# Kernel optimization log

Measured on AMD Instinct MI355X. Metric: run time of the kernel, lower is better.

## Reference

```python
import math
import jax, jax.numpy as jnp
from jax import lax
import numpy as np

D_MODEL = 1024
BATCH = 8
SEQ = 8192
DEPTH = 2

GRID_W = 64
CTX_LEN = 256
N_BRANCH = 3
BRANCH_W = 1024
Q_BLOCK = 128
EPS = 1e-6
ROPE_BASE = 10000.0
NEG_INF = -1e30

MLA_HEADS = 8
MLA_NOPE = 64
MLA_ROPE = 32
MLA_V = 128
MLA_Q_RANK = 384
MLA_KV_RANK = 256

DIFF_HEADS = 8
DIFF_HD = 64
DIFF_V = 2 * DIFF_HD

SWA_HEADS = 16
SWA_KV_HEADS = 4
SWA_GROUP = SWA_HEADS // SWA_KV_HEADS
SWA_HD = 64
WINDOW = 128

IN_SPLITS = (MLA_Q_RANK, MLA_KV_RANK, MLA_ROPE,
             DIFF_HEADS * 2 * DIFF_HD, DIFF_HEADS * 2 * DIFF_HD, DIFF_HEADS * DIFF_V,
             SWA_HEADS * SWA_HD, SWA_KV_HEADS * SWA_HD, SWA_KV_HEADS * SWA_HD,
             N_BRANCH * BRANCH_W, N_BRANCH * D_MODEL)
D_IN = sum(IN_SPLITS)


def rms_norm(x, g):
    xf = x.astype(jnp.float32)
    y = xf * lax.rsqrt(jnp.mean(xf * xf, axis=-1, keepdims=True) + EPS)
    return (y * g.astype(jnp.float32)).astype(x.dtype)


def split_cols(p):
    idx = np.cumsum(np.array(IN_SPLITS))[:-1].tolist()
    return jnp.split(p, idx, axis=-1)


def axial_rope_tables(row, col, rot_dim):
    n_freq = rot_dim // 4
    inv_freq = ROPE_BASE ** (-jnp.arange(n_freq, dtype=jnp.float32) / n_freq)
    ang = jnp.concatenate([row.astype(jnp.float32)[:, None] * inv_freq,
                           col.astype(jnp.float32)[:, None] * inv_freq], axis=-1)
    return jnp.cos(ang), jnp.sin(ang)


def apply_rope(x, cos, sin):
    half = x.shape[-1] // 2
    x1, x2 = x[..., :half], x[..., half:]
    cs = cos[:, None, :].astype(x.dtype)
    sn = sin[:, None, :].astype(x.dtype)
    return jnp.concatenate([x1 * cs - x2 * sn, x2 * cs + x1 * sn], axis=-1)


def sweep_query_blocks(fn, *qs):
    b, n = qs[0].shape[:2]
    nb = n // Q_BLOCK
    blocked = tuple(jnp.moveaxis(q.reshape(b, nb, Q_BLOCK, *q.shape[2:]), 1, 0) for q in qs)
    out = lax.map(lambda args: fn(*args), (jnp.arange(nb),) + blocked)
    out = jnp.moveaxis(out, 0, 1)
    return out.reshape(b, n, *out.shape[3:])


def dense_attend(q, k, v):
    s = jnp.einsum('bqhd,bkhd->bhqk', q * (q.shape[-1] ** -0.5), k)
    p = jax.nn.softmax(s.astype(jnp.float32), axis=-1).astype(v.dtype)
    return jnp.einsum('bhqk,bkhd->bqhd', p, v)


def diff_attend(q, k, v, lam):
    s = jnp.einsum('bqhmd,bkhmd->bhmqk', q * (DIFF_HD ** -0.5), k)
    p = jax.nn.softmax(s.astype(jnp.float32), axis=-1)
    a = (p[:, :, 0] - lam * p[:, :, 1]).astype(v.dtype)
    return jnp.einsum('bhqk,bkhd->bqhd', a, v)


def diff_post(o, subln, lam_init):
    b, n = o.shape[:2]
    return (rms_norm(o, subln) * (1.0 - lam_init)).reshape(b, n, DIFF_HEADS * DIFF_V)


def sink_softmax(sink, parts):
    b, h, g, q = parts[0].shape[:4]
    sk = jnp.broadcast_to(sink.astype(jnp.float32).reshape(1, h, g, 1, 1), (b, h, g, q, 1))
    p = jax.nn.softmax(jnp.concatenate([sk] + [s.astype(jnp.float32) for s in parts], axis=-1), axis=-1)
    out, off = [], 1
    for s in parts:
        out.append(p[..., off:off + s.shape[-1]])
        off += s.shape[-1]
    return out


def mla_heads(qc, kvc, kr, q_norm, w_uq, kv_norm, w_ukv, rope):
    b, n = qc.shape[:2]
    q = (rms_norm(qc, q_norm) @ w_uq).reshape(b, n, MLA_HEADS, MLA_NOPE + MLA_ROPE)
    kv = (rms_norm(kvc, kv_norm) @ w_ukv).reshape(b, n, MLA_HEADS, MLA_NOPE + MLA_V)
    q_nope, q_rot = q[..., :MLA_NOPE], q[..., MLA_NOPE:]
    k_nope, v = kv[..., :MLA_NOPE], kv[..., MLA_NOPE:]
    k_rot = kr[:, :, None, :]
    if rope is not None:
        q_rot = apply_rope(q_rot, *rope)
        k_rot = apply_rope(k_rot, *rope)
    k_rot = jnp.broadcast_to(k_rot, (b, n, MLA_HEADS, MLA_ROPE))
    return (jnp.concatenate([q_nope, q_rot], axis=-1), jnp.concatenate([k_nope, k_rot], axis=-1), v)


def diff_heads(q, k, v, rope):
    b, n = q.shape[:2]
    q = q.reshape(b, n, 2 * DIFF_HEADS, DIFF_HD)
    k = k.reshape(b, n, 2 * DIFF_HEADS, DIFF_HD)
    if rope is not None:
        q = apply_rope(q, *rope)
        k = apply_rope(k, *rope)
    return (q.reshape(b, n, DIFF_HEADS, 2, DIFF_HD), k.reshape(b, n, DIFF_HEADS, 2, DIFF_HD),
            v.reshape(b, n, DIFF_HEADS, DIFF_V))


def swa_heads(q, k, v, rope):
    b, n = q.shape[:2]
    q = q.reshape(b, n, SWA_HEADS, SWA_HD)
    k = k.reshape(b, n, SWA_KV_HEADS, SWA_HD)
    v = v.reshape(b, n, SWA_KV_HEADS, SWA_HD)
    if rope is not None:
        q = apply_rope(q, *rope)
        k = apply_rope(k, *rope)
    return q, k, v


def swa_latent(q, k, v, k_ctx, v_ctx, sink):
    b, n_seq = q.shape[:2]
    span = Q_BLOCK + 2 * WINDOW
    pad = ((0, 0), (WINDOW, WINDOW), (0, 0), (0, 0))
    kp, vp = jnp.pad(k, pad), jnp.pad(v, pad)

    def block(i, qb):
        start = i * Q_BLOCK
        kb = lax.dynamic_slice_in_dim(kp, start, span, axis=1)
        vb = lax.dynamic_slice_in_dim(vp, start, span, axis=1)
        qpos = start + jnp.arange(Q_BLOCK)
        kpos = start - WINDOW + jnp.arange(span)
        mask = (jnp.abs(qpos[:, None] - kpos[None, :]) <= WINDOW) & (kpos >= 0)[None, :] & (kpos < n_seq)[None, :]
        qg = qb.reshape(b, Q_BLOCK, SWA_KV_HEADS, SWA_GROUP, SWA_HD) * (SWA_HD ** -0.5)
        s_loc = jnp.where(mask, jnp.einsum('bqhgd,bkhd->bhgqk', qg, kb).astype(jnp.float32), NEG_INF)
        s_ctx = jnp.einsum('bqhgd,bkhd->bhgqk', qg, k_ctx)
        p_ctx, p_loc = sink_softmax(sink, (s_ctx, s_loc))
        o = (jnp.einsum('bhgqk,bkhd->bqhgd', p_ctx.astype(v.dtype), v_ctx)
             + jnp.einsum('bhgqk,bkhd->bqhgd', p_loc.astype(v.dtype), vb))
        return o.reshape(b, Q_BLOCK, SWA_HEADS * SWA_HD)

    return sweep_query_blocks(block, q)


def swa_context(q, k, v, sink):
    b, n = q.shape[:2]
    qg = q.reshape(b, n, SWA_KV_HEADS, SWA_GROUP, SWA_HD) * (SWA_HD ** -0.5)
    (p,) = sink_softmax(sink, (jnp.einsum('bqhgd,bkhd->bhgqk', qg, k),))
    o = jnp.einsum('bhgqk,bkhd->bqhgd', p.astype(v.dtype), v)
    return o.reshape(b, n, SWA_HEADS * SWA_HD)


def merge_branches(ys, z, gm, w_branch, w_out):
    terms = []
    for r, y in enumerate(ys):
        zr = z[..., r * BRANCH_W:(r + 1) * BRANCH_W]
        gr = gm[..., r * D_MODEL:(r + 1) * D_MODEL]
        terms.append(jax.nn.sigmoid(gr) * ((y * jax.nn.silu(zr)) @ w_branch[r]))
    return (terms[0] + terms[1] + terms[2]) @ w_out


def hybrid_layer(x, ctx, mod_lat, mod_ctx, rope_mla, rope_hd, norm_g, w_in,
                 mla_q_norm, mla_w_uq, mla_kv_norm, mla_w_ukv,
                 lam, lam_init, diff_subln, swa_sink, w_branch, w_out, need_ctx):
    shift, scale, gate = jnp.split(mod_lat[:, None, :], 3, axis=-1)
    shift_c, scale_c, gate_c = jnp.split(mod_ctx, 3, axis=-1)
    h_lat = rms_norm(x, norm_g) * (1.0 + scale) + shift
    h_ctx = rms_norm(ctx, norm_g) * (1.0 + scale_c) + shift_c
    qc_l, kvc_l, kr_l, dq_l, dk_l, dv_l, sq_l, sk_l, sv_l, z_l, gm_l = split_cols(h_lat @ w_in)
    qc_c, kvc_c, kr_c, dq_c, dk_c, dv_c, sq_c, sk_c, sv_c, z_c, gm_c = split_cols(h_ctx @ w_in)

    mq_l, mk_l, mv_l = mla_heads(qc_l, kvc_l, kr_l, mla_q_norm, mla_w_uq, mla_kv_norm, mla_w_ukv, rope_mla)
    mq_c, mk_c, mv_c = mla_heads(qc_c, kvc_c, kr_c, mla_q_norm, mla_w_uq, mla_kv_norm, mla_w_ukv, None)
    mk_all = jnp.concatenate([mk_c, mk_l], axis=1)
    mv_all = jnp.concatenate([mv_c, mv_l], axis=1)
    b, n = x.shape[:2]
    ya_l = sweep_query_blocks(lambda i, qb: dense_attend(qb, mk_all, mv_all), mq_l).reshape(b, n, BRANCH_W)

    dq_l, dk_l, dv_l = diff_heads(dq_l, dk_l, dv_l, rope_hd)
    dq_c, dk_c, dv_c = diff_heads(dq_c, dk_c, dv_c, None)
    dk_all = jnp.concatenate([dk_c, dk_l], axis=1)
    dv_all = jnp.concatenate([dv_c, dv_l], axis=1)
    yb_l = diff_post(sweep_query_blocks(lambda i, qb: diff_attend(qb, dk_all, dv_all, lam), dq_l),
                     diff_subln, lam_init)

    sq_l, sk_l, sv_l = swa_heads(sq_l, sk_l, sv_l, rope_hd)
    sq_c, sk_c, sv_c = swa_heads(sq_c, sk_c, sv_c, None)
    yc_l = swa_latent(sq_l, sk_l, sv_l, sk_c, sv_c, swa_sink)

    x = x + gate * merge_branches((ya_l, yb_l, yc_l), z_l, gm_l, w_branch, w_out)

    if need_ctx:
        bc, nc = ctx.shape[:2]
        ya_c = dense_attend(mq_c, mk_c, mv_c).reshape(bc, nc, BRANCH_W)
        yb_c = diff_post(diff_attend(dq_c, dk_c, dv_c, lam), diff_subln, lam_init)
        yc_c = swa_context(sq_c, sk_c, sv_c, swa_sink)
        ctx = ctx + gate_c * merge_branches((ya_c, yb_c, yc_c), z_c, gm_c, w_branch, w_out)
    return x, ctx


def setup_inputs(seed: int = 0) -> dict:
    key = jax.random.key(seed)
    ks = jax.random.split(key, 22)
    f32 = jnp.float32

    def nrm(k, shape, s):
        return jax.random.normal(k, shape, f32) * s

    L = DEPTH
    return {
        'x': nrm(ks[0], (BATCH, SEQ, D_MODEL), 1.0),
        'c': nrm(ks[1], (BATCH, D_MODEL), 1.0),
        'ctx': nrm(ks[2], (BATCH, CTX_LEN, D_MODEL), 1.0),
        'c_ctx': nrm(ks[3], (D_MODEL,), 1.0),
        'w_mod': nrm(ks[4], (L, D_MODEL, 3 * D_MODEL), D_MODEL ** -0.5),
        'b_mod': nrm(ks[5], (L, 3 * D_MODEL), 0.01),
        'norm_g': 1.0 + nrm(ks[6], (L, D_MODEL), 0.02),
        'w_in': nrm(ks[7], (L, D_MODEL, D_IN), D_MODEL ** -0.5),
        'mla_q_norm': 1.0 + nrm(ks[8], (L, MLA_Q_RANK), 0.02),
        'mla_w_uq': nrm(ks[9], (L, MLA_Q_RANK, MLA_HEADS * (MLA_NOPE + MLA_ROPE)), MLA_Q_RANK ** -0.5),
        'mla_kv_norm': 1.0 + nrm(ks[10], (L, MLA_KV_RANK), 0.02),
        'mla_w_ukv': nrm(ks[11], (L, MLA_KV_RANK, MLA_HEADS * (MLA_NOPE + MLA_V)), MLA_KV_RANK ** -0.5),
        'diff_lq1': nrm(ks[12], (L, DIFF_HD), 0.1),
        'diff_lk1': nrm(ks[13], (L, DIFF_HD), 0.1),
        'diff_lq2': nrm(ks[14], (L, DIFF_HD), 0.1),
        'diff_lk2': nrm(ks[15], (L, DIFF_HD), 0.1),
        'diff_subln': 1.0 + nrm(ks[16], (L, DIFF_V), 0.02),
        'swa_sink': nrm(ks[17], (L, SWA_HEADS), 0.5),
        'w_branch': nrm(ks[18], (L, N_BRANCH, BRANCH_W, D_MODEL), BRANCH_W ** -0.5),
        'w_out': nrm(ks[19], (L, D_MODEL, D_MODEL), D_MODEL ** -0.5),
        'final_norm': 1.0 + nrm(ks[20], (D_MODEL,), 0.02),
    }


def reference(x, c, ctx, c_ctx, w_mod, b_mod, norm_g, w_in, mla_q_norm, mla_w_uq, mla_kv_norm, mla_w_ukv,
              diff_lq1, diff_lk1, diff_lq2, diff_lk2, diff_subln, swa_sink, w_branch, w_out, final_norm):
    n_lat = x.shape[1]
    ROWS = n_lat // GRID_W
# ... rest of the reference not shown
```

## Files before the change

### kernel.hip

```cpp
#include <hip/hip_runtime.h>
#include <hip/hip_cooperative_groups.h>
#include <cstdio>
#include <cstdint>
namespace cg = cooperative_groups;

#define DI __device__ __forceinline__
#define LAS __attribute__((address_space(3)))
__device__ __forceinline__ int tid_l() { int t = threadIdx.x; asm volatile("" : "+v"(t)); return t; }
__device__ __forceinline__ int bid_l() { int b = blockIdx.x; asm volatile("" : "+s"(b)); return b; }
__device__ __forceinline__ int lnd(int x) { asm volatile("" : "+s"(x)); return x; }
__device__ __forceinline__ int grd_l() { int g = gridDim.x; asm volatile("" : "+s"(g)); return g; }
typedef unsigned short bf16_t;
typedef short bf16x8 __attribute__((ext_vector_type(8)));
typedef short s16x4 __attribute__((ext_vector_type(4)));
typedef float f32x4 __attribute__((ext_vector_type(4)));
typedef float f32x16 __attribute__((ext_vector_type(16)));
typedef unsigned u32x4 __attribute__((ext_vector_type(4)));
typedef unsigned u32x2 __attribute__((ext_vector_type(2)));

constexpr int DM = 1024, NBATCH = 8, SEQ = 8192, CTX = 256, RB = CTX + SEQ;
constexpr int GB = 2, NGRP = NBATCH / GB, R = GB * RB;
constexpr int NP = 11520;
constexpr int C_QC = 0, C_KVC = 384, C_KR = 640, C_DQ = 768, C_DK = 1792, C_DV = 2816, C_SQ = 3840, C_SK = 4864, C_SV = 5120, C_Z = 5376, C_GM = 8448;
constexpr int D_IN = 11424;
// ... 194 lines not shown
#undef PG8_SCHED
}
}
struct EpiIn {
    static constexpr bool PERM = true, AFTER_DRAIN = false;
    unsigned char* ws;
    DI void operator()(const f32x4 (&acc)[2][2][4][2], const pg8::Unit& u, int wr, int wc, int fr, int fq) const {
        bf16_t* P = (bf16_t*)(ws + WS_P); const float* cosH = (const float*)(ws + WS_COSH); const float* sinH = (const float*)(ws + WS_SINH); const float* cosM = (const float*)(ws + WS_COSM); const float* sinM = (const float*)(ws + WS_SINM);
        const int pn = u.pn; const bool ctxt = (u.pm % 33) == 0;
        int mode = 0; float sc = 1.f;
        if ((pn >= 3 && pn <= 10) || (pn >= 15 && pn <= 19)) mode = 1;
        if (pn == 2) mode = 2;
        if ((pn >= 3 && pn <= 6) || (pn >= 15 && pn <= 18)) sc = QS64;
        if (ctxt) mode = 0;
        const int rowt = u.pm * 256 + wr * 64 + fr, colb = pn * 256 + wc * 32 + 8 * fq;
#pragma unroll
        for (int ai = 0; ai < 2; ++ai)
#pragma unroll
            for (int m = 0; m < 4; ++m) {
                const int row = rowt + ai * 128 + m * 16; const int pos = (row % RB) - CTX;
                bf16_t* rowp = P + (size_t)row * NP;
#pragma unroll
                for (int bj = 0; bj < 2; ++bj) {
                    const int col0 = colb + bj * 128;
                    f32x4 v0 = acc[ai][bj][m][0], v1 = acc[ai][bj][m][1];
                    if (pn <= 2) {
                        float s8 = (v0[0] * v0[0] + v0[1] * v0[1]) + (v0[2] * v0[2] + v0[3] * v0[3]) + (v1[0] * v1[0] + v1[1] * v1[1]) + (v1[2] * v1[2] + v1[3] * v1[3]);
                        s8 += __shfl_xor(s8, 16); s8 += __shfl_xor(s8, 32);
                        const int slice = pn * 8 + bj * 4 + wc;
                        if (fq == 0 && slice < 20) ((float*)(ws + WS_PART))[(size_t)row * 20 + slice] = s8;
                    }
                    if (mode == 1) { const int p0 = (col0 & 63) >> 1; const f32x4 cs = *(const f32x4*)(cosH + (size_t)pos * 32 + p0), sn = *(const f32x4*)(sinH + (size_t)pos * 32 + p0); rope8(v0, v1, cs, sn); }
                    else if (mode == 2 && col0 >= C_KR && col0 < C_KR + 32) { const int p0 = (col0 - C_KR) >> 1; const f32x4 cs = *(const f32x4*)(cosM + (size_t)pos * 16 + p0), sn = *(const f32x4*)(sinM + (size_t)pos * 16 + p0); rope8(v0, v1, cs, sn); }
                    v0 = v0 * sc; v1 = v1 * sc;
                    const u32x4 w8 = pack8(v0, v1);
                    *(u32x4*)(rowp + col0) = w8;
                    if (pn == 2 && col0 >= C_KR && col0 < C_KR + 32) {
                        bf16_t* km = (bf16_t*)(ws + WS_KM) + (size_t)row * 768 + 64 + (col0 - C_KR);
#pragma unroll
                        for (int h = 0; h < 8; ++h) *(u32x4*)(km + h * 96) = w8;
                    }
                }
            }
    }
};
struct EpiQ {
    static constexpr bool PERM = true, AFTER_DRAIN = false;
    unsigned char* ws;
    DI void operator()(const f32x4 (&acc)[2][2][4][2], const pg8::Unit& u, int wr, int wc, int fr, int fq) const {
        bf16_t* QM = (bf16_t*)(ws + WS_QM); const float* cosM = (const float*)(ws + WS_COSM); const float* sinM = (const float*)(ws + WS_SINM);
        const bool ctxt = (u.pm % 33) == 0;
        const int rowt = u.pm * 256 + wr * 64 + fr, colb = u.pn * 256 + wc * 32 + 8 * fq;
#pragma unroll
        for (int ai = 0; ai < 2; ++ai)
#pragma unroll
            for (int m = 0; m < 4; ++m) {
                const int row = rowt + ai * 128 + m * 16; const int pos = (row % RB) - CTX;
                const float* pr = (const float*)(ws + WS_PART) + (size_t)row * 20;
                const f32x4 q0 = *(const f32x4*)pr, q1 = *(const f32x4*)(pr + 4), q2 = *(const f32x4*)(pr + 8);
                const float rq = QS96 / sqrtf((((q0[0] + q0[1]) + (q0[2] + q0[3])) + ((q1[0] + q1[1]) + (q1[2] + q1[3])) + ((q2[0] + q2[1]) + (q2[2] + q2[3]))) * (1.0f / 384.0f) + EPS);
#pragma unroll
                for (int bj = 0; bj < 2; ++bj) {
                    const int col0 = colb + bj * 128, within = col0 % 96;
                    f32x4 v0 = acc[ai][bj][m][0], v1 = acc[ai][bj][m][1];
                    if (!ctxt && within >= 64) { const int p0 = (within - 64) >> 1; const f32x4 cs = *(const f32x4*)(cosM + (size_t)pos * 16 + p0), sn = *(const f32x4*)(sinM + (size_t)pos * 16 + p0); rope8(v0, v1, cs, sn); }
                    v0 = v0 * rq; v1 = v1 * rq;
                    *(u32x4*)(QM + (size_t)row * 768 + col0) = pack8(v0, v1);
                }
                asm volatile("" ::: "memory");
            }
    }
};
struct EpiKV {
    static constexpr bool PERM = true, AFTER_DRAIN = false;
    unsigned char* ws;
    DI void operator()(const f32x4 (&acc)[2][2][4][2], const pg8::Unit& u, int wr, int wc, int fr, int fq) const {
        bf16_t* KM = (bf16_t*)(ws + WS_KM); bf16_t* VM = (bf16_t*)(ws + WS_VM);
        const int rowt = u.pm * 256 + wr * 64 + fr, colb = u.pn * 256 + wc * 32 + 8 * fq;
#pragma unroll
        for (int ai = 0; ai < 2; ++ai)
#pragma unroll
            for (int m = 0; m < 4; ++m) {
                const int row = rowt + ai * 128 + m * 16;
                const float* pr = (const float*)(ws + WS_PART) + (size_t)row * 20 + 12;
                const f32x4 k0 = *(const f32x4*)pr, k1 = *(const f32x4*)(pr + 4);
                const float rkv = 1.0f / sqrtf((((k0[0] + k0[1]) + (k0[2] + k0[3])) + ((k1[0] + k1[1]) + (k1[2] + k1[3]))) * (1.0f / 256.0f) + EPS);
#pragma unroll
                for (int bj = 0; bj < 2; ++bj) {
                    const int col0 = colb + bj * 128;
                    bf16_t* dst = (col0 < 512) ? KM + (size_t)row * 768 + (col0 >> 6) * 96 + (col0 & 63) : VM + (size_t)row * 1024 + (col0 - 512);
                    *(u32x4*)dst = pack8(acc[ai][bj][m][0] * rkv, acc[ai][bj][m][1] * rkv);
                }
                asm volatile("" ::: "memory");
            }
    }
};
template <bool DRYE> struct EpiBrT {
    static constexpr bool PERM = true, AFTER_DRAIN = false;
    unsigned char* ws;
    DI void operator()(const f32x4 (&acc)[2][2][4][2], const pg8::Unit& u, int wr, int wc, int fr, int fq) const {
        bf16_t* P = (bf16_t*)(ws + WS_P);
        unsigned chk = 0u;
        const int rowt = u.pm * 256 + wr * 64 + fr, colb = u.pn * 256 + wc * 32 + 8 * fq;
#pragma unroll
        for (int ai = 0; ai < 2; ++ai)
#pragma unroll
            for (int m = 0; m < 4; ++m) {
                const int row = rowt + ai * 128 + m * 16;
#pragma unroll
                for (int bj = 0; bj < 2; ++bj) {
                    bf16_t* p = P + (size_t)row * NP + C_GM + colb + bj * 128;
                    const u32x4 g = *(const u32x4*)p;
                    f32x4 v0 = acc[ai][bj][m][0], v1 = acc[ai][bj][m][1];
                    v0[0] *= sigm_f(bflo(g.x)); v0[1] *= sigm_f(bfhi(g.x)); v0[2] *= sigm_f(bflo(g.y)); v0[3] *= sigm_f(bfhi(g.y));
                    v1[0] *= sigm_f(bflo(g.z)); v1[1] *= sigm_f(bfhi(g.z)); v1[2] *= sigm_f(bflo(g.w)); v1[3] *= sigm_f(bfhi(g.w));
                    { const u32x4 w_ = pack8(v0, v1); if (!DRYE) *(u32x4*)p = w_; else chk ^= w_.x ^ w_.y ^ w_.z ^ w_.w; }
                }
            }
        if (DRYE && chk == 0x12345678u) *(unsigned*)P = chk;
    }
};
template <bool DRYE> struct EpiOutT {
    static constexpr bool PERM = true, AFTER_DRAIN = false;
    int l, g; const float* xsrc; float* xdst; const float* ctxsrc; unsigned char* ws;
    DI void operator()(const f32x4 (&acc)[2][2][4][2], const pg8::Unit& u, int wr, int wc, int fr, int fq) const {
        float* ctxdst = (float*)(ws + WS_CTX); const float* mod = (const float*)(ws + WS_MOD) + (size_t)l * 9 * 3072;
        const int pmb = u.pm % 33, b = g * GB + u.pm / 33; const bool ctxt = pmb == 0;
        if (ctxt && l != 0) return;
        const float* gate = mod + (size_t)(ctxt ? 8 : b) * 3072 + 2048;
        const int colb = u.pn * 256 + wc * 32 + 8 * fq;
#pragma unroll
        for (int ai = 0; ai < 2; ++ai)
#pragma unroll
            for (int m = 0; m < 4; ++m) {
                const int j = pmb * 256 + ai * 128 + wr * 64 + m * 16 + fr;
                const size_t idx = ctxt ? ((size_t)b * CTX + j) * DM : ((size_t)b * SEQ + (j - CTX)) * DM;
                const float* s = (ctxt ? ctxsrc : xsrc) + idx; float* d = (ctxt ? ctxdst : xdst) + idx;
#pragma unroll
                for (int bj = 0; bj < 2; ++bj) {
                    const int col0 = colb + bj * 128;
                    const f32x4 g0 = *(const f32x4*)(gate + col0), g1 = *(const f32x4*)(gate + col0 + 4);
                    const f32x4 x0 = *(const f32x4*)(s + col0), x1 = *(const f32x4*)(s + col0 + 4);
                    if (!DRYE || x0[0] == 12345.678f) { *(f32x4*)(d + col0) = x0 + g0 * acc[ai][bj][m][0];
                    *(f32x4*)(d + col0 + 4) = x1 + g1 * acc[ai][bj][m][1]; }
                }
            }
    }
};

#define MFMA32(a, b, c) __builtin_amdgcn_mfma_f32_32x32x16_bf16((a), (b), (c), 0, 0, 0)
DI s16x4 tr16(const LAS unsigned char* p) { typedef short v4i16_t __attribute__((ext_vector_type(4))); return __builtin_bit_cast(s16x4, __builtin_amdgcn_ds_read_tr16_b64_v4i16((LAS v4i16_t*)p)); }
constexpr int AT_KOFF = 0, AT_KBUFMAX = 13312, AT_VOFF = 3 * AT_KBUFMAX, AT_VBUFMAX = 20480, AT_SOFF = AT_VOFF + 3 * AT_VBUFMAX, AT_QOFF = AT_SOFF + 1024;
static_assert(AT_QOFF + 8 * 6144 <= LDS_BYTES, "attention LDS map");
#ifndef AT_NOPF
#define AT_NOPF 1
#endif
#ifndef AT_IGLP
#define AT_IGLP -1
#endif
#ifndef AT_QLMIN
#define AT_QLMIN 64
#endif
#ifndef AT_PVKS
#define AT_PVKS 1
#endif
#ifndef AT_SGB
#define AT_SGB 0
#endif
#ifndef AT_PV8
#define AT_PV8 1
#endif
#ifndef AT_NOSBAR
#define AT_NOSBAR 1
#endif
#if AT_NOSBAR
#define SBAR() do {} while (0)
#else
#define SBAR() __builtin_amdgcn_sched_barrier(0)
#endif
#ifndef PROBE_MODE
#define PROBE_MODE 0
#endif
#ifndef DRY_SEL
#define DRY_SEL 7
#endif
#ifndef AT_QL
#define AT_QL 1
#endif
#ifndef AT_SB
#define AT_SB 0
#endif
template <int DQK, bool QL>
DI void at_qkt(f32x16& p0, f32x16& p1, const LAS unsigned char* kb, const bf16x8* qf, const LAS unsigned char* qb) {
    constexpr int KSTR = DQK + 8;
#pragma unroll
    for (int r = 0; r < 16; ++r) { p0[r] = 0.f; p1[r] = 0.f; }
#pragma unroll
    for (int ds = 0; ds < DQK / 16; ++ds) {
        const bf16x8 k0 = *(const LAS bf16x8*)(kb + ds * 32), k1 = *(const LAS bf16x8*)(kb + 32 * (KSTR * 2) + ds * 32);
        bf16x8 q; if (QL) q = *(const LAS bf16x8*)(qb + ds * 1024); else q = qf[ds];
        p0 = MFMA32(k0, q, p0); p1 = MFMA32(k1, q, p1);
        if (AT_SB && DQK > 64 && (ds & 1)) __builtin_amdgcn_sched_barrier(0x7f); }
}
DI void at_mask(f32x16& p0, f32x16& p1, int dk) {
#pragma unroll
    for (int r = 0; r < 16; ++r) { const int d = dk + (r & 3) + 8 * (r >> 2);
        if (d > 128 || d < -128) p0[r] = NEGBIG;
        if (d + 32 > 128 || d + 32 < -128) p1[r] = NEGBIG; }
}
DI void at_psm(f32x16& p0, f32x16& p1, float& mrun, float& alpha) {
    float ma = fmaxf(fmaxf(p0[0], p0[1]), p0[2]), mb = fmaxf(fmaxf(p1[0], p1[1]), p1[2]);
    ma = fmaxf(fmaxf(ma, p0[3]), p1[3]);
#pragma unroll
    for (int r = 4; r < 16; r += 2) { ma = fmaxf(fmaxf(ma, p0[r]), p0[r + 1]); mb = fmaxf(fmaxf(mb, p1[r]), p1[r + 1]); }
    float mx = fmaxf(ma, mb);
    { auto rr = __builtin_amdgcn_permlane32_swap(__float_as_uint(mx), __float_as_uint(mx), false, false); mx = fmaxf(__uint_as_float(rr[0]), __uint_as_float(rr[1])); }
    const bool keep = __all(mx - mrun <= THR);
    const float mn = keep ? mrun : fmaxf(mrun, mx); alpha = __builtin_amdgcn_exp2f(mrun - mn); mrun = mn;
#pragma unroll
    for (int r = 0; r < 16; ++r) { p0[r] -= mrun; p1[r] -= mrun; }
#pragma unroll
    for (int r = 0; r < 16; ++r) p0[r] = __builtin_amdgcn_exp2f(p0[r]);
}
DI void at_fsm(f32x16& p0, f32x16& p1, float alpha, float& lrun, bf16x8* pa) {
#pragma unroll
    for (int r = 0; r < 16; ++r) p1[r] = __builtin_amdgcn_exp2f(p1[r]);
    float ps = 0.f;
#pragma unroll
    for (int r = 0; r < 16; ++r) ps += p0[r] + p1[r];
    lrun = lrun * alpha + ps;
    u32x4 w;
    w.x = pk2(p0[0], p0[1]); w.y = pk2(p0[2], p0[3]); w.z = pk2(p0[4], p0[5]); w.w = pk2(p0[6], p0[7]); pa[0] = __builtin_bit_cast(bf16x8, w);
    w.x = pk2(p0[8], p0[9]); w.y = pk2(p0[10], p0[11]); w.z = pk2(p0[12], p0[13]); w.w = pk2(p0[14], p0[15]); pa[1] = __builtin_bit_cast(bf16x8, w);
    w.x = pk2(p1[0], p1[1]); w.y = pk2(p1[2], p1[3]); w.z = pk2(p1[4], p1[5]); w.w = pk2(p1[6], p1[7]); pa[2] = __builtin_bit_cast(bf16x8, w);
    w.x = pk2(p1[8], p1[9]); w.y = pk2(p1[10], p1[11]); w.z = pk2(p1[12], p1[13]); w.w = pk2(p1[14], p1[15]); pa[3] = __builtin_bit_cast(bf16x8, w);
}
DI void at_fsm_fake(f32x16& p0, f32x16& p1, bf16x8* pa) {
    u32x4 w;
    w.x = pk2(p0[0], p0[1]); w.y = pk2(p0[2], p0[3]); w.z = pk2(p0[4], p0[5]); w.w = pk2(p0[6], p0[7]); pa[0] = __builtin_bit_cast(bf16x8, w);
    w.x = pk2(p0[8], p0[9]); w.y = pk2(p0[10], p0[11]); w.z = pk2(p0[12], p0[13]); w.w = pk2(p0[14], p0[15]); pa[1] = __builtin_bit_cast(bf16x8, w);
    w.x = pk2(p1[0], p1[1]); w.y = pk2(p1[2], p1[3]); w.z = pk2(p1[4], p1[5]); w.w = pk2(p1[6], p1[7]); pa[2] = __builtin_bit_cast(bf16x8, w);
    w.x = pk2(p1[8], p1[9]); w.y = pk2(p1[10], p1[11]); w.z = pk2(p1[12], p1[13]); w.w = pk2(p1[14], p1[15]); pa[3] = __builtin_bit_cast(bf16x8, w);
}
template <int DV>
DI void at_pv(f32x16* o, const LAS unsigned char* vb, const bf16x8* pa) {
    constexpr int VSTR = DV + 32;
#if AT_PVKS
#pragma unroll
    for (int ks = 0; ks < 4; ++ks) {
        s16x4 vlo[DV / 32], vhi[DV / 32];
#pragma unroll
        for (int db = 0; db < DV / 32; ++db) { vlo[db] = tr16(vb + (16 * ks) * (VSTR * 2) + db * 64); vhi[db] = tr16(vb + (16 * ks + 8) * (VSTR * 2) + db * 64); }
#pragma unroll
        for (int db = 0; db < DV / 32; ++db) { const bf16x8 vf = __builtin_shufflevector(vlo[db], vhi[db], 0, 1, 2, 3, 4, 5, 6, 7); o[db] = MFMA32(pa[ks], vf, o[db]); }
    }
#else
#pragma unroll
    for (int db = 0; db < DV / 32; ++db) {
        s16x4 vlo[4], vhi[4];
#pragma unroll
        for (int ks = 0; ks < 4; ++ks) { vlo[ks] = tr16(vb + (16 * ks) * (VSTR * 2) + db * 64); vhi[ks] = tr16(vb + (16 * ks + 8) * (VSTR * 2) + db * 64); }
#pragma unroll
        for (int ks = 0; ks < 4; ++ks) { const bf16x8 vf = __builtin_shufflevector(vlo[ks], vhi[ks], 0, 1, 2, 3, 4, 5, 6, 7); o[db] = MFMA32(pa[ks], vf, o[db]); }
    }
#endif
}
template <int DV>
DI void at_scale_o(f32x16* o, LAS float* scw, float val, int r32, int hi) {
    if (hi == 0) scw[r32] = val;
    __builtin_amdgcn_wave_barrier(); asm volatile("" ::: "memory");
#pragma unroll
    for (int g4 = 0; g4 < 4; ++g4) { const f32x4 a4 = *(const LAS f32x4*)(scw + 8 * g4 + 4 * hi);
#pragma unroll
        for (int db = 0; db < DV / 32; ++db) { o[db][4 * g4 + 0] *= a4[0]; o[db][4 * g4 + 1] *= a4[1]; o[db][4 * g4 + 2] *= a4[2]; o[db][4 * g4 + 3] *= a4[3]; } }
    __builtin_amdgcn_wave_barrier(); asm volatile("" ::: "memory");
}
template <int DQK, int DV, int OUTM, bool MASKED>
DI void attn_unit(LAS unsigned char* lds, const bf16_t* Qp, int ldq, const bf16_t* Kp, int ldk, const bf16_t* Vp, int ldv,
                  int nA, int rowB0, int nB, int posB0, int qpos0, float m0, float l0,
                  bf16_t* Og, int ldo, float* Of, int ldof) {
    constexpr int KSTR = DQK + 8, VSTR = DV + 32, KBUF = 64 * KSTR * 2, VBUF = 64 * VSTR * 2;
    constexpr int KCH = DQK / 8, VCH = DV / 8, NKC = 64 * KCH, NVC = 64 * VCH, KRN = (NKC + 511) / 512, VRN = (NVC + 511) / 512;
    static_assert(KBUF <= AT_KBUFMAX && VBUF <= AT_VBUFMAX, "attention LDS map");
    const int tid = tid_l(), lane = tid & 63, wid = __builtin_amdgcn_readfirstlane(tid >> 6), r32 = lane & 31, hi = lane >> 5;
#ifndef AT_QL
#define AT_QL 1
#endif
#ifndef AT_SB
#define AT_SB 0
#endif
    constexpr bool QL = AT_QL && (DQK > AT_QLMIN);
    bf16x8 qf[QL ? 1 : DQK / 16];
    const LAS unsigned char* qb = lds + AT_QOFF + wid * 6144 + lane * 16;
    { const bf16_t* qrow = Qp + (size_t)(32 * wid + r32) * ldq + 8 * hi;
#pragma unroll
      for (int ds = 0; ds < DQK / 16; ++ds) { const bf16x8 v = *(const bf16x8*)(qrow + 16 * ds); if (QL) *(LAS bf16x8*)(lds + AT_QOFF + wid * 6144 + lane * 16 + ds * 1024) = v; else qf[QL ? 0 : ds] = v; }
      if (QL) { __builtin_amdgcn_wave_barrier(); asm volatile("s_waitcnt lgkmcnt(0)" ::: "memory"); } }
    f32x16 o[DV / 32];
#pragma unroll
    for (int db = 0; db < DV / 32; ++db)
#pragma unroll
        for (int r = 0; r < 16; ++r) o[db][r] = 0.f;
    float mrun = m0, lrun = (hi == 0) ? l0 : 0.f;
    LAS float* scw = (LAS float*)(lds + AT_SOFF) + wid * 32;
    const int NT = nA + nB;
    const LAS unsigned char* kb0 = lds + AT_KOFF + r32 * (KSTR * 2) + hi * 16;
    const LAS unsigned char* vb0 = lds + AT_VOFF + (4 * hi + ((lane & 15) >> 2)) * (VSTR * 2) + (16 * ((lane >> 4) & 1) + 4 * (lane & 3)) * 2;
    const int dk0 = posB0 + 4 * hi - (qpos0 + 32 * wid + r32) - 64 * nA;
    u32x4 kreg[KRN], vreg[VRN];
    int kgo[KRN], klo[KRN], vgo[VRN], vlo_[VRN];
#pragma unroll
    for (int i_ = 0; i_ < KRN; ++i_) { int c_ = tid + 512 * i_; if (c_ >= NKC) c_ -= 512; const int r_ = c_ / KCH, cc_ = c_ % KCH; kgo[i_] = r_ * ldk + cc_ * 8; klo[i_] = AT_KOFF + r_ * (KSTR * 2) + cc_ * 16; }
#pragma unroll
    for (int i_ = 0; i_ < VRN; ++i_) { int c_ = tid + 512 * i_; if (c_ >= NVC) c_ -= 512; const int r_ = c_ / VCH, cc_ = c_ % VCH; vgo[i_] = r_ * ldv + cc_ * 8; vlo_[i_] = AT_VOFF + r_ * (VSTR * 2) + cc_ * 16; }
    const __amdgpu_buffer_rsrc_t rK = __builtin_amdgcn_make_buffer_rsrc((void*)Kp, 0, 0x7fffffff, 0x00020000), rV = __builtin_amdgcn_make_buffer_rsrc((void*)Vp, 0, 0x7fffffff, 0x00020000);
#define AT_GLOAD(t) do { const int row0_ = (t) < nA ? 64 * (t) : rowB0 + 64 * ((t) - nA); const int sk_ = row0_ * ldk * 2, sv_ = row0_ * ldv * 2; \
        _Pragma("unroll") for (int i_ = 0; i_ < KRN; ++i_) kreg[i_] = __builtin_amdgcn_raw_buffer_load_b128(rK, kgo[i_] * 2, sk_, 0); \
        _Pragma("unroll") for (int i_ = 0; i_ < VRN; ++i_) vreg[i_] = __builtin_amdgcn_raw_buffer_load_b128(rV, vgo[i_] * 2, sv_, 0); } while (0)
#define AT_SWRITE(buf) do { \
        _Pragma("unroll") for (int i_ = 0; i_ < KRN; ++i_) *(LAS u32x4*)(lds + (buf) * KBUF + klo[i_]) = kreg[i_]; \
        _Pragma("unroll") for (int i_ = 0; i_ < VRN; ++i_) *(LAS u32x4*)(lds + (buf) * VBUF + vlo_[i_]) = vreg[i_]; } while (0)
    unsigned pfv = 0u, pfacc = 0u;
    const int pft = tid & 255;
    const bf16_t* pfb = (pft < 128) ? Kp + (pft >> 1) * ldk + (pft & 1) * (DQK - 2) : Vp + ((pft - 128) >> 1) * ldv + (pft & 1) * (DV - 2);
    const int pfs = (pft < 128) ? ldk : ldv;
    constexpr int PFD = 4;
#if AT_NOPF
#define AT_PF(t) do {} while (0)
#else
#define AT_PF(t) do { pfacc ^= pfv; const int tt_ = (t) < NT ? (t) : NT - 1; const int row0_ = tt_ < nA ? 64 * tt_ : rowB0 + 64 * (tt_ - nA); \
        pfv = *(const unsigned*)(pfb + (size_t)row0_ * pfs); } while (0)
#endif
#define AT_MASK(P0, P1, t) do { if (MASKED && (t) >= nA) at_mask(P0, P1, dk0 + 64 * (t)); } while (0)
#define AT_RESC(al) do { if (__any((al) < 1.f)) at_scale_o<DV>(o, scw, (al), r32, hi); } while (0)
    constexpr int DRYP = (OUTM == 2) ? PROBE_MODE : 0;
    f32x16 pA0, pA1, pB0, pB1; float alA, alB; bf16x8 pa[4];
    AT_PF(1); AT_PF(2); AT_PF(3);
    AT_GLOAD(0); AT_SWRITE(0); __syncthreads();
    AT_GLOAD(1);
    at_qkt<DQK, QL>(pA0, pA1, kb0, qf, qb); AT_MASK(pA0, pA1, 0); at_psm(pA0, pA1, mrun, alA);
    AT_SWRITE(1); __syncthreads();
    int bp = 0, bc = 1, bn = 2;
    constexpr int NMF = 2 * (DQK / 16) + 4 * (DV / 32);
#if AT_IGLP >= 0
#define AT_SCHED() __builtin_amdgcn_iglp_opt(AT_IGLP)
#elif AT_SGB
#define AT_SCHED() do { _Pragma("unroll") for (int i_ = 0; i_ < NMF; ++i_) { __builtin_amdgcn_sched_group_barrier(0x008, 1, 0); __builtin_amdgcn_sched_group_barrier(0x100, 2, 0); __builtin_amdgcn_sched_group_barrier(0x002, AT_SGB, 0); } } while (0)
#else
#define AT_SCHED() do {} while (0)
#endif
#define AT_ROT() do { bp = bc; bc = bn; bn = (bn == 2) ? 0 : bn + 1; } while (0)
    for (int j = 1; j + 1 < ((DRYP == 6) ? 2 : NT); j += 2) {
        SBAR(); if (DRYP != 5) at_qkt<DQK, QL>(pB0, pB1, kb0 + bc * KBUF, qf, qb); else { _Pragma("unroll") for (int r_ = 0; r_ < 16; ++r_) { pB0[r_] = o[0][r_] * 1e-3f; pB1[r_] = o[1][r_] * 1e-3f; } } AT_MASK(pB0, pB1, j);
        if (!(DRYP >= 1)) { AT_GLOAD(j + 1); AT_PF(j + PFD); }
        if (DRYP != 3) at_fsm(pA0, pA1, alA, lrun, pa); else at_fsm_fake(pA0, pA1, pa); SBAR();
        if (DRYP != 4) at_pv<DV>(o, vb0 + bp * VBUF, pa); else { o[0][0] += __builtin_bit_cast(float, (int)pa[0][0] + (int)pa[1][1] + (int)pa[2][2] + (int)pa[3][3]); } if (DRYP != 3) at_psm(pB0, pB1, mrun, alB); else alB = 1.f;
        AT_SCHED();
        if (!(DRYP >= 1)) AT_SWRITE(bn);
        AT_RESC(alB); if (DRYP != 2) __syncthreads(); AT_ROT();
        SBAR(); if (DRYP != 5) at_qkt<DQK, QL>(pA0, pA1, kb0 + bc * KBUF, qf, qb); else { _Pragma("unroll") for (int r_ = 0; r_ < 16; ++r_) { pA0[r_] = o[0][r_] * 1e-3f; pA1[r_] = o[1][r_] * 1e-3f; } } AT_MASK(pA0, pA1, j + 1);
        if (!(DRYP >= 1)) { AT_GLOAD(j + 2); AT_PF(j + 1 + PFD); }
        if (DRYP != 3) at_fsm(pB0, pB1, alB, lrun, pa); else at_fsm_fake(pB0, pB1, pa); SBAR();
        if (DRYP != 4) at_pv<DV>(o, vb0 + bp * VBUF, pa); else { o[0][0] += __builtin_bit_cast(float, (int)pa[0][0] + (int)pa[1][1] + (int)pa[2][2] + (int)pa[3][3]); } if (DRYP != 3) at_psm(pA0, pA1, mrun, alA); else alA = 1.f;
        AT_SCHED();
        if (!(DRYP >= 1)) AT_SWRITE(bn);
        AT_RESC(alA); if (DRYP != 2) __syncthreads(); AT_ROT();
    }
    SBAR(); at_qkt<DQK, QL>(pB0, pB1, kb0 + bc * KBUF, qf, qb); AT_MASK(pB0, pB1, NT - 1);
    at_fsm(pA0, pA1, alA, lrun, pa); SBAR();
    at_pv<DV>(o, vb0 + bp * VBUF, pa); at_psm(pB0, pB1, mrun, alB);
    AT_RESC(alB);
    at_fsm(pB0, pB1, alB, lrun, pa); SBAR();
    at_pv<DV>(o, vb0 + bc * VBUF, pa);
#undef AT_ROT
#undef AT_SCHED
    pfacc ^= pfv;
    if (__builtin_expect(pfacc == 0x9e3779b9u && lrun == 12345.678f, 0)) scw[0] = 1.f;
#undef AT_GLOAD
#undef AT_PF
#undef AT_SWRITE
#undef AT_MASK
#undef AT_RESC
    { const float lt = lrun + __shfl_xor(lrun, 32); at_scale_o<DV>(o, scw, 1.0f / lt, r32, hi); }
    if (OUTM == 0) {
#pragma unroll
        for (int db = 0; db < DV / 32; ++db) {
            bf16_t* pb = Og + (size_t)(32 * wid + 4 * hi) * ldo + 32 * db + r32;
            bf16_t zz[16];
#pragma unroll
            for (int r = 0; r < 16; ++r) zz[r] = pb[(size_t)((r & 3) + 8 * (r >> 2)) * ldo];
#pragma unroll
            for (int r = 0; r < 16; ++r) { const float z = __uint_as_float((unsigned)zz[r] << 16); pb[(size_t)((r & 3) + 8 * (r >> 2)) * ldo] = (bf16_t)(pk2(o[db][r] * silu_f(z), 0.f) & 0xffffu); }
        }
    } else {
#pragma unroll
        for (int db = 0; db < DV / 32; ++db)
#pragma unroll
            for (int r = 0; r < 16; ++r) {
                const int q = (r & 3) + 8 * (r >> 2) + 4 * hi;
                if (OUTM == 1) { Of[(size_t)(32 * wid + q) * ldof + 32 * db + r32] = o[db][r]; }
                else { if (lrun == 12345.678f) Of[(size_t)(32 * wid + q) * ldof + 32 * db + r32] = o[db][r]; }
            }
    }
    __syncthreads();
}

struct Args { const float* in[21]; float* out; unsigned char* ws; };
typedef const __attribute__((address_space(4))) Args* ArgsP;
DI ArgsP args_ptr() { ArgsP p = (ArgsP)__builtin_amdgcn_kernarg_segment_ptr(); asm volatile("" : "+s"(p)); return p; }
enum { I_X = 0, I_C, I_CTX, I_CCTX, I_WMOD, I_BMOD, I_NORMG, I_WIN, I_QNORM, I_WUQ, I_KVNORM, I_WUKV, I_LQ1, I_LK1, I_LQ2, I_LK2, I_SUBLN, I_SINK, I_WBR, I_WOUT, I_FNORM };

DI int colmap(int kind, int n) {
    if (kind == 1) {
        if (n < C_KR) return n;
        if (n < C_KR + 32) { const int e = n - C_KR; return C_KR + (e >> 1) + 16 * (e & 1); }
        if (n < C_DQ) return -1;
        if ((n >= C_DQ && n < C_DV) || (n >= C_SQ && n < C_SV)) { const int w = n & 63; return (n - w) - 96 + (w >> 1) + 32 * (w & 1); }
        return n - 96;
    }
    if (kind == 2) { const int h = n / 96, e = n % 96; if (e < 64) return n; const int e2 = e - 64; return h * 96 + 64 + (e2 >> 1) + 16 * (e2 & 1); }
    if (kind == 3) { if (n < 512) return (n >> 6) * 192 + (n & 63); const int n2 = n - 512; return (n2 >> 7) * 192 + 64 + (n2 & 127); }
    return n;
}
DI void transpose_item(const float* W, int ldw, int kind, const float* rowscale, bf16_t* WT, int ldd, int koff, LAS float* scr, int item, int nblk, int lane) {
    const int kb = item / nblk, nb = item % nblk, k0 = 64 * kb, n0 = 32 * nb;
    const int oc = colmap(kind, n0 + (lane & 31));
#pragma unroll 8
    for (int i = 0; i < 32; ++i) { const int kk = 2 * i + (lane >> 5); float v = 0.f; if (oc >= 0) v = W[(size_t)(k0 + kk) * ldw + oc]; if (rowscale) v *= rowscale[k0 + kk]; scr[kk * 33 + (lane & 31)] = v; }
    __builtin_amdgcn_wave_barrier(); asm volatile("s_waitcnt lgkmcnt(0)" ::: "memory");
    const int c = lane & 7;
#pragma unroll
    for (int j = 0; j < 4; ++j) { const int n = (lane >> 3) + 8 * j; const LAS float* s = scr + (8 * c) * 33 + n;
        u32x4 o; o.x = pk2(s[0 * 33], s[1 * 33]); o.y = pk2(s[2 * 33], s[3 * 33]); o.z = pk2(s[4 * 33], s[5 * 33]); o.w = pk2(s[6 * 33], s[7 * 33]);
        *(u32x4*)(WT + (size_t)(n0 + n) * ldd + koff + k0 + 8 * c) = o; }
    __builtin_amdgcn_wave_barrier(); asm volatile("s_waitcnt lgkmcnt(0)" ::: "memory");
}
DI void prologue(ArgsP ap, LAS unsigned char* lds) {
    const int tid = tid_l(), lane = tid & 63, wid = __builtin_amdgcn_readfirstlane(tid >> 6);
    unsigned char* ws = ap->ws;
    LAS float* scr = (LAS float*)(lds + wid * 8448);
    const int gw = bid_l() * 8 + wid, NGW = grd_l() * 8;
    constexpr int I_IN = 16 * (NP / 32), I_UQ = 6 * 24, I_UKV = 4 * 48, I_SQ = 16 * 32, PER_L = I_IN + I_UQ + I_UKV + 6 * I_SQ;
    for (int it = gw; it < 2 * PER_L; it += NGW) {
        const int l = it / PER_L; int r = it % PER_L;
        if (r < I_IN) { transpose_item(ap->in[I_WIN] + (size_t)l * 1024 * D_IN, D_IN, 1, nullptr, (bf16_t*)(ws + WS_WIN) + (size_t)l * NP * 1024, 1024, 0, scr, r, NP / 32, lane); continue; } r -= I_IN;
        if (r < I_UQ) { transpose_item(ap->in[I_WUQ] + (size_t)l * 384 * 768, 768, 2, ap->in[I_QNORM] + l * 384, (bf16_t*)(ws + WS_WUQ) + (size_t)l * 768 * 384, 384, 0, scr, r, 24, lane); continue; } r -= I_UQ;
        if (r < I_UKV) { transpose_item(ap->in[I_WUKV] + (size_t)l * 256 * 1536, 1536, 3, ap->in[I_KVNORM] + l * 256, (bf16_t*)(ws + WS_WUKV) + (size_t)l * 1536 * 256, 256, 0, scr, r, 48, lane); continue; } r -= I_UKV;
        if (r < 3 * I_SQ) { const int br = r / I_SQ; transpose_item(ap->in[I_WBR] + ((size_t)l * 3 + br) * 1024 * 1024, 1024, 0, nullptr, (bf16_t*)(ws + WS_WB) + ((size_t)l * 3 + br) * 1024 * 1024, 1024, 0, scr, r % I_SQ, 32, lane); continue; } r -= 3 * I_SQ;
        { const int rep = r / I_SQ; transpose_item(ap->in[I_WOUT] + (size_t)l * 1024 * 1024, 1024, 0, nullptr, (bf16_t*)(ws + WS_WO3) + (size_t)l * 1024 * 3072, 3072, rep * 1024, scr, r % I_SQ, 32, lane); }
    }
    const int gt = bid_l() * 512 + tid, NGT = grd_l() * 512;
    for (int i = gt; i < SEQ * 48; i += NGT) {
        const int pos = i / 48, p = i % 48; const float frow = (float)(pos >> 6), fcol = (float)(pos & 63);
        float ang; float* cd; float* sd;
        if (p < 32) { const int f = p & 15; const float inv = powf(10000.0f, -(float)f / 16.0f); ang = (p < 16 ? frow : fcol) * inv; cd = (float*)(ws + WS_COSH) + pos * 32 + p; sd = (float*)(ws + WS_SINH) + pos * 32 + p; }
        else { const int pp = p - 32, f = pp & 7; const float inv = powf(10000.0f, -(float)f / 8.0f); ang = (pp < 8 ? frow : fcol) * inv; cd = (float*)(ws + WS_COSM) + pos * 16 + pp; sd = (float*)(ws + WS_SINM) + pos * 16 + pp; }
        *cd = __cosf(ang); *sd = __sinf(ang);
    }
    for (int it = gw; it < 2 * 16 * 48; it += NGW) {
        const int l = it / 768, rem = it % 768, kc = rem / 48, nb = rem % 48; const int k = kc * 64 + lane;
        float sv[9];
#pragma unroll
        for (int v = 0; v < 8; ++v) sv[v] = silu_f(ap->in[I_C][v * 1024 + k]);
        sv[8] = silu_f(ap->in[I_CCTX][k]);
        float acc[9];
#pragma unroll
        for (int v = 0; v < 9; ++v) acc[v] = 0.f;
        const float* w = ap->in[I_WMOD] + ((size_t)l * 1024 + kc * 64) * 3072 + nb * 64 + lane;
#pragma unroll 8
        for (int kk = 0; kk < 64; ++kk) { const float wv = w[(size_t)kk * 3072];
#pragma unroll
            for (int v = 0; v < 9; ++v) acc[v] += __uint_as_float(__builtin_amdgcn_readlane(__float_as_uint(sv[v]), kk)) * wv; }
        float* mp = (float*)(ws + WS_MODP) + ((size_t)(l * 16 + kc) * 9) * 3072 + nb * 64 + lane;
#pragma unroll
        for (int v = 0; v < 9; ++v) mp[(size_t)v * 3072] = acc[v];
    }
}
DI void mod_finalize(ArgsP ap) {
    const int tid = tid_l();
    const int gt = bid_l() * 512 + tid, NGT = grd_l() * 512;
    const float* mp = (const float*)(ap->ws + WS_MODP); float* mod = (float*)(ap->ws + WS_MOD);
    for (int i = gt; i < 2 * 9 * 3072; i += NGT) {
        const int l = i / (9 * 3072), rem = i % (9 * 3072), n = rem % 3072;
        float s = ap->in[I_BMOD][l * 3072 + n];
#pragma unroll
        for (int kc = 0; kc < 16; ++kc) s += mp[(size_t)(l * 16 + kc) * 9 * 3072 + rem];
        mod[i] = s;
    }
}
DI void ph_norm_mod(ArgsP ap, int l, int g) {
    const int tid = tid_l(), lane = tid & 63, wid = __builtin_amdgcn_readfirstlane(tid >> 6);
    const int gw = bid_l() * 8 + wid, NGW = grd_l() * 8;
    const float* ng = ap->in[I_NORMG] + l * 1024; const float* mod = (const float*)(ap->ws + WS_MOD) + (size_t)l * 9 * 3072;
    const float* xs = (l == 0) ? ap->in[I_X] : ap->out; const float* cs = (l == 0) ? ap->in[I_CTX] : (const float*)(ap->ws + WS_CTX);
    bf16_t* H = (bf16_t*)(ap->ws + WS_H);
    for (int r = gw; r < R; r += NGW) {
        const int bl = r / RB, j = r % RB, b = g * GB + bl;
        const float* src; const float* md;
        if (j < CTX) { src = cs + ((size_t)b * CTX + j) * DM; md = mod + 8 * 3072; } else { src = xs + ((size_t)b * SEQ + (j - CTX)) * DM; md = mod + (size_t)b * 3072; }
        f32x4 v[4]; float ss = 0.f;
#pragma unroll
        for (int q = 0; q < 4; ++q) { v[q] = *(const f32x4*)(src + 4 * (lane + 64 * q)); ss += (v[q][0] * v[q][0] + v[q][1] * v[q][1]) + (v[q][2] * v[q][2] + v[q][3] * v[q][3]); }
        const float rstd = 1.0f / sqrtf(wave_sum(ss) * (1.0f / DM) + EPS);
#pragma unroll
        for (int q = 0; q < 4; ++q) { const int idx = 4 * (lane + 64 * q);
            const f32x4 gg = *(const f32x4*)(ng + idx), sh = *(const f32x4*)(md + idx), sc = *(const f32x4*)(md + 1024 + idx);
            const f32x4 y = (v[q] * rstd * gg) * (sc + 1.0f) + sh;
            u32x2 w; w.x = pk2(y[0], y[1]); w.y = pk2(y[2], y[3]); *(u32x2*)(H + (size_t)r * DM + idx) = w; }
    }
}
DI void ph_mla_norm(ArgsP ap) {
    const int tid = tid_l(), lane = tid & 63, wid = __builtin_amdgcn_readfirstlane(tid >> 6);
    const int gw = bid_l() * 8 + wid, NGW = grd_l() * 8;
    const bf16_t* P = (const bf16_t*)(ap->ws + WS_P); bf16_t* AQ = (bf16_t*)(ap->ws + WS_AQ); bf16_t* AKV = (bf16_t*)(ap->ws + WS_AKV); bf16_t* KM = (bf16_t*)(ap->ws + WS_KM);
    for (int r = gw; r < R; r += NGW) {
        const bf16_t* row = P + (size_t)r * NP;
        const u32x4 c0 = *(const u32x4*)(row + 8 * lane);
        u32x4 c1 = {0u, 0u, 0u, 0u}; if (lane < 20) c1 = *(const u32x4*)(row + 8 * (64 + lane));
        float f0[8] = {bflo(c0.x), bfhi(c0.x), bflo(c0.y), bfhi(c0.y), bflo(c0.z), bfhi(c0.z), bflo(c0.w), bfhi(c0.w)};
        float f1[8] = {bflo(c1.x), bfhi(c1.x), bflo(c1.y), bfhi(c1.y), bflo(c1.z), bfhi(c1.z), bflo(c1.w), bfhi(c1.w)};
        float s0 = 0.f, s1 = 0.f;
#pragma unroll
        for (int i = 0; i < 8; ++i) { s0 += f0[i] * f0[i]; s1 += f1[i] * f1[i]; }
        const float sq = wave_sum(lane < 48 ? s0 : 0.f);
        const float skv = wave_sum((lane >= 48 ? s0 : 0.f) + (lane < 16 ? s1 : 0.f));
        const float rq = 1.0f / sqrtf(sq * (1.0f / 384.0f) + EPS), rkv = 1.0f / sqrtf(skv * (1.0f / 256.0f) + EPS);
// ... 281 lines not shown
```

Measured before the change: 18.86 ms.

## Use lazy online-softmax rescaling in attention, skipping per-tile row max

Adds an AT_LAZY attention main loop, on by default. Instead of computing a per-tile row max before the exponentials, it uses the running max directly and only rescales when the summed probabilities exceed a large bound. This removes the max reduction, the cross-lane permlane swap and the ballot from the common path of every KV tile. It also drops the SBAR scheduling barriers. The risk is bf16 precision and overflow when logits grow between tiles, since the exponentials can exceed 1 before the rare rescale triggers.

```diff
diff --git a/kernel.hip b/kernel.hip
--- a/kernel.hip
+++ b/kernel.hip
@@ -370,6 +370,9 @@
 DI s16x4 tr16(const LAS unsigned char* p) { typedef short v4i16_t __attribute__((ext_vector_type(4))); return __builtin_bit_cast(s16x4, __builtin_amdgcn_ds_read_tr16_b64_v4i16((LAS v4i16_t*)p)); }
 constexpr int AT_KOFF = 0, AT_KBUFMAX = 13312, AT_VOFF = 3 * AT_KBUFMAX, AT_VBUFMAX = 20480, AT_SOFF = AT_VOFF + 3 * AT_VBUFMAX, AT_QOFF = AT_SOFF + 1024;
 static_assert(AT_QOFF + 8 * 6144 <= LDS_BYTES, "attention LDS map");
+#ifndef AT_LAZY
+#define AT_LAZY 1
+#endif
 #ifndef AT_NOPF
 #define AT_NOPF 1
 #endif
@@ -439,6 +442,38 @@
     for (int r = 0; r < 16; ++r) { p0[r] -= mrun; p1[r] -= mrun; }
 #pragma unroll
     for (int r = 0; r < 16; ++r) p0[r] = __builtin_amdgcn_exp2f(p0[r]);
+}
+DI void at_psm_lazy(f32x16& p0, f32x16& p1, float mrun) {
+#pragma unroll
+    for (int r = 0; r < 16; ++r) { p0[r] -= mrun; p1[r] -= mrun; }
+#pragma unroll
+    for (int r = 0; r < 16; ++r) p0[r] = __builtin_amdgcn_exp2f(p0[r]);
+}
+DI void at_fsm_lazy(f32x16& p0, f32x16& p1, float& mrun, float& alpha, float& lrun, bf16x8* pa) {
+#pragma unroll
+    for (int r = 0; r < 16; ++r) p1[r] = __builtin_amdgcn_exp2f(p1[r]);
+    float ps = 0.f;
+#pragma unroll
+    for (int r = 0; r < 16; ++r) ps += p0[r] + p1[r];
+    alpha = 1.f;
+    if (__builtin_expect(__any(!(ps <= 1048576.0f)), 0)) {
+        float ma = fmaxf(fmaxf(p0[0], p0[1]), p0[2]), mb = fmaxf(fmaxf(p1[0], p1[1]), p1[2]);
+        ma = fmaxf(fmaxf(ma, p0[3]), p1[3]);
+#pragma unroll
+        for (int r = 4; r < 16; r += 2) { ma = fmaxf(fmaxf(ma, p0[r]), p0[r + 1]); mb = fmaxf(fmaxf(mb, p1[r]), p1[r + 1]); }
+        float mx = fmaxf(ma, mb);
+        { auto rr = __builtin_amdgcn_permlane32_swap(__float_as_uint(mx), __float_as_uint(mx), false, false); mx = fmaxf(__uint_as_float(rr[0]), __uint_as_float(rr[1])); }
+        const float d = fmaxf(__builtin_amdgcn_logf(mx), 0.f);
+        alpha = __builtin_amdgcn_exp2f(-d); mrun += d; ps *= alpha;
+#pragma unroll
+        for (int r = 0; r < 16; ++r) { p0[r] *= alpha; p1[r] *= alpha; }
+    }
+    lrun = lrun * alpha + ps;
+    u32x4 w;
+    w.x = pk2(p0[0], p0[1]); w.y = pk2(p0[2], p0[3]); w.z = pk2(p0[4], p0[5]); w.w = pk2(p0[6], p0[7]); pa[0] = __builtin_bit_cast(bf16x8, w);
+    w.x = pk2(p0[8], p0[9]); w.y = pk2(p0[10], p0[11]); w.z = pk2(p0[12], p0[13]); w.w = pk2(p0[14], p0[15]); pa[1] = __builtin_bit_cast(bf16x8, w);
+    w.x = pk2(p1[0], p1[1]); w.y = pk2(p1[2], p1[3]); w.z = pk2(p1[4], p1[5]); w.w = pk2(p1[6], p1[7]); pa[2] = __builtin_bit_cast(bf16x8, w);
+    w.x = pk2(p1[8], p1[9]); w.y = pk2(p1[10], p1[11]); w.z = pk2(p1[12], p1[13]); w.w = pk2(p1[14], p1[15]); pa[3] = __builtin_bit_cast(bf16x8, w);
 }
 DI void at_fsm(f32x16& p0, f32x16& p1, float alpha, float& lrun, bf16x8* pa) {
 #pragma unroll
@@ -557,6 +592,9 @@
     AT_GLOAD(0); AT_SWRITE(0); __syncthreads();
     AT_GLOAD(1);
     at_qkt<DQK, QL>(pA0, pA1, kb0, qf, qb); AT_MASK(pA0, pA1, 0); at_psm(pA0, pA1, mrun, alA);
+#if AT_LAZY
+    lrun *= alA;
+#endif
     AT_SWRITE(1); __syncthreads();
     int bp = 0, bc = 1, bn = 2;
     constexpr int NMF = 2 * (DQK / 16) + 4 * (DV / 32);
@@ -568,6 +606,31 @@
 #define AT_SCHED() do {} while (0)
 #endif
 #define AT_ROT() do { bp = bc; bc = bn; bn = (bn == 2) ? 0 : bn + 1; } while (0)
+#if AT_LAZY
+    for (int j = 1; j + 1 < NT; j += 2) {
+        at_qkt<DQK, QL>(pB0, pB1, kb0 + bc * KBUF, qf, qb); AT_MASK(pB0, pB1, j);
+        AT_GLOAD(j + 1);
+        at_fsm_lazy(pA0, pA1, mrun, alA, lrun, pa);
+        AT_RESC(alA);
+        at_pv<DV>(o, vb0 + bp * VBUF, pa); at_psm_lazy(pB0, pB1, mrun);
+        AT_SWRITE(bn);
+        __syncthreads(); AT_ROT();
+        at_qkt<DQK, QL>(pA0, pA1, kb0 + bc * KBUF, qf, qb); AT_MASK(pA0, pA1, j + 1);
+        AT_GLOAD(j + 2);
+        at_fsm_lazy(pB0, pB1, mrun, alB, lrun, pa);
+        AT_RESC(alB);
+        at_pv<DV>(o, vb0 + bp * VBUF, pa); at_psm_lazy(pA0, pA1, mrun);
+        AT_SWRITE(bn);
+        __syncthreads(); AT_ROT();
+    }
+    at_qkt<DQK, QL>(pB0, pB1, kb0 + bc * KBUF, qf, qb); AT_MASK(pB0, pB1, NT - 1);
+    at_fsm_lazy(pA0, pA1, mrun, alA, lrun, pa);
+    AT_RESC(alA);
+    at_pv<DV>(o, vb0 + bp * VBUF, pa); at_psm_lazy(pB0, pB1, mrun);
+    at_fsm_lazy(pB0, pB1, mrun, alB, lrun, pa);
+    AT_RESC(alB);
+    at_pv<DV>(o, vb0 + bc * VBUF, pa);
+#else
     for (int j = 1; j + 1 < ((DRYP == 6) ? 2 : NT); j += 2) {
         SBAR(); if (DRYP != 5) at_qkt<DQK, QL>(pB0, pB1, kb0 + bc * KBUF, qf, qb); else { _Pragma("unroll") for (int r_ = 0; r_ < 16; ++r_) { pB0[r_] = o[0][r_] * 1e-3f; pB1[r_] = o[1][r_] * 1e-3f; } } AT_MASK(pB0, pB1, j);
         if (!(DRYP >= 1)) { AT_GLOAD(j + 1); AT_PF(j + PFD); }
@@ -590,6 +653,7 @@
     AT_RESC(alB);
     at_fsm(pB0, pB1, alB, lrun, pa); SBAR();
     at_pv<DV>(o, vb0 + bc * VBUF, pa);
+#endif
 #undef AT_ROT
 #undef AT_SCHED
     pfacc ^= pfv;
```

After: 18.54 ms. No clear change (-1.7%).
